# Performance work log

Measured on AMD Instinct MI355X. Metric: run time of the kernel, lower is better.

## Reference

```python
"""Hybrid YOCO-style decoder trunk: RG-LRU layers (self-decoder) followed by forgetting-attention layers (cross-decoder).

Inputs:  x (BATCH, SEQ, D_MODEL) float32 residual stream, mem (BATCH, 256, D_MODEL) float32 memory tokens, plus weights.
Output:  (BATCH, SEQ, D_MODEL).
Layers 0..N_A-1 (mixer A): RMSNorm -> one combined projection [lru-x | lru-gate | mem-query] -> causal conv4 + RG-LRU (gelu gated)
  in parallel with 4-head memory cross-attention -> concat -> one output projection -> residual; RMSNorm -> PEER -> residual.
After the last A layer (including its PEER): one shared K / V / forget-gate projection of the stream (QK-normed keys,
  cumulative log forget gates), reused by every B layer.
Layers N_A..DEPTH-1 (mixer B): RMSNorm -> one combined projection [fox-query | mem-query] -> causal forgetting attention
  against the shared K/V in 128-query blocks, in parallel with memory cross-attention -> concat -> one output projection
  -> residual; RMSNorm -> PEER -> residual.
"""
import jax, jax.numpy as jnp
from jax import lax

D_MODEL = 2048
BATCH = 4
SEQ = 4096
DEPTH = 2

HEAD_DIM = 128
MIX_WIDTH = D_MODEL
MEM_WIDTH = D_MODEL // 4
N_MEM_HEADS = MEM_WIDTH // HEAD_DIM
N_MEM = 256
LRU_WIDTH = MIX_WIDTH - MEM_WIDTH
N_LRU_BLOCKS = LRU_WIDTH // HEAD_DIM
FOX_WIDTH = MIX_WIDTH - MEM_WIDTH
N_FOX_HEADS = FOX_WIDTH // HEAD_DIM
CONV_WIDTH = 4
LRU_C = 8.0
BLOCK_Q = 128
PEER_HEADS = 8
N_KEYS = 128
N_EXPERTS = N_KEYS * N_KEYS
PEER_TOPK = 16
D_QUERY = 256
PEER_HALF = D_QUERY // 2
PEER_CHUNK = 128
N_A_LAYERS = (DEPTH + 1) // 2
N_B_LAYERS = DEPTH // 2
RMS_EPS = 1e-6


def rmsnorm(x, g):
    xf = x.astype(jnp.float32)
    y = xf * lax.rsqrt(jnp.mean(xf * xf, axis=-1, keepdims=True) + RMS_EPS)
    return (y * g.astype(jnp.float32)).astype(x.dtype)


def causal_conv(x, w, b):
    c = x.shape[-1]
    y = lax.conv_general_dilated(x, w[:, None, :], window_strides=(1,), padding=((CONV_WIDTH - 1, 0),),
                                 dimension_numbers=('NWC', 'WIO', 'NWC'), feature_group_count=c)
    return y + b


def rg_lru(x, gate_w, gate_b, lam):
    b_, s_, c_ = x.shape
    xb = x.reshape(b_, s_, N_LRU_BLOCKS, HEAD_DIM)
    gates = (jnp.einsum('bsnc,ncg->bsng', xb, gate_w) + gate_b).astype(jnp.float32)
    r = jax.nn.sigmoid(gates[..., :HEAD_DIM]).reshape(b_, s_, c_)
    i = jax.nn.sigmoid(gates[..., HEAD_DIM:]).reshape(b_, s_, c_)
    log_a = -LRU_C * r * jax.nn.softplus(-lam.astype(jnp.float32))
    a = jnp.exp(log_a)
    u = jnp.sqrt(-jnp.expm1(2.0 * log_a)) * (i * x.astype(jnp.float32))

    def combine(left, right):
        a1, b1 = left
        a2, b2 = right
        return a1 * a2, a2 * b1 + b2

    _, h = lax.associative_scan(combine, (a, u), axis=1)
    return h.astype(x.dtype)


def mem_attention(qm, mem_n, w_kv, q_g, k_g):
    b_, s_, _ = qm.shape
    kv = mem_n @ w_kv
    k = rmsnorm(kv[..., :MEM_WIDTH].reshape(b_, N_MEM, N_MEM_HEADS, HEAD_DIM), k_g)
    v = kv[..., MEM_WIDTH:].reshape(b_, N_MEM, N_MEM_HEADS, HEAD_DIM)
    q = rmsnorm(qm.reshape(b_, s_, N_MEM_HEADS, HEAD_DIM), q_g)
    s = jnp.einsum('bshd,bmhd->bhsm', q, k).astype(jnp.float32) * (HEAD_DIM ** -0.5)
    p = jax.nn.softmax(s, axis=-1)
    o = jnp.einsum('bhsm,bmhd->bshd', p.astype(v.dtype), v)
    return o.reshape(b_, s_, MEM_WIDTH)


def shared_kv(x, norm_g, w_kvf, b_f, k_g):
    b_, s_, _ = x.shape
    z = rmsnorm(x, norm_g) @ w_kvf
    k = rmsnorm(z[..., :FOX_WIDTH].reshape(b_, s_, N_FOX_HEADS, HEAD_DIM), k_g)
    v = z[..., FOX_WIDTH:2 * FOX_WIDTH].reshape(b_, s_, N_FOX_HEADS, HEAD_DIM)
    log_f = jax.nn.log_sigmoid((z[..., 2 * FOX_WIDTH:] + b_f).astype(jnp.float32))
    c = jnp.cumsum(log_f, axis=1).transpose(0, 2, 1)
    return k, v, c


def forgetting_attention(q, k, v, c):
    b_, s_, h_, d_ = q.shape
    n_blocks = s_ // BLOCK_Q
    qb = q.reshape(b_, n_blocks, BLOCK_Q, h_, d_).transpose(1, 0, 2, 3, 4)
    cb = c.reshape(b_, h_, n_blocks, BLOCK_Q).transpose(2, 0, 1, 3)
    key_pos = jnp.arange(s_)

    def one_block(args):
        qi, ci, blk = args
        s = jnp.einsum('bqhd,bkhd->bhqk', qi, k).astype(jnp.float32) * (HEAD_DIM ** -0.5)
        s = s + ci[..., :, None] - c[:, :, None, :]
        q_pos = blk * BLOCK_Q + jnp.arange(BLOCK_Q)
        mask = key_pos[None, :] <= q_pos[:, None]
        s = jnp.where(mask, s, -jnp.inf)
        p = jax.nn.softmax(s, axis=-1)
        return jnp.einsum('bhqk,bkhd->bqhd', p.astype(v.dtype), v)

    out = lax.map(one_block, (qb, cb, jnp.arange(n_blocks)))
    return out.transpose(1, 0, 2, 3, 4).reshape(b_, s_, h_ * d_)


def peer(h, w_q, subkeys, u, v):
    b_, s_, d_ = h.shape
    t_ = b_ * s_
    hf = h.reshape(t_, d_)
    q = (hf @ w_q).reshape(t_, PEER_HEADS, 2, PEER_HALF)
    scores = jnp.einsum('thpc,hpkc->thpk', q, subkeys).astype(jnp.float32)
    top_s, top_i = lax.top_k(scores, PEER_TOPK)
    cand_s = top_s[:, :, 0, :, None] + top_s[:, :, 1, None, :]
    cand_i = top_i[:, :, 0, :, None] * N_KEYS + top_i[:, :, 1, None, :]
    best_s, best_j = lax.top_k(cand_s.reshape(t_, PEER_HEADS, PEER_TOPK * PEER_TOPK), PEER_TOPK)
    idx = jnp.take_along_axis(cand_i.reshape(t_, PEER_HEADS, PEER_TOPK * PEER_TOPK), best_j, axis=-1)
    g = jax.nn.softmax(best_s, axis=-1).astype(h.dtype)
    n_sel = PEER_HEADS * PEER_TOPK
    n_chunks = t_ // PEER_CHUNK

    def one_chunk(args):
        xc, ic, gc = args
        act = jax.nn.gelu(jnp.einsum('ced,cd->ce', u[ic], xc))
        return jnp.einsum('ce,ced->cd', gc * act, v[ic])

    out = lax.map(one_chunk, (hf.reshape(n_chunks, PEER_CHUNK, d_),
                              idx.reshape(n_chunks, PEER_CHUNK, n_sel),
                              g.reshape(n_chunks, PEER_CHUNK, n_sel)))
    return out.reshape(b_, s_, d_)


def setup_inputs(seed: int = 0) -> dict:
    key = jax.random.key(seed)
    ks = jax.random.split(key, 32)
    f32 = jnp.float32
    nrm = lambda k, shape, scale: jax.random.normal(k, shape, f32) * scale
    gain = lambda k, shape: 1.0 + 0.02 * jax.random.normal(k, shape, f32)
    a0 = jax.random.uniform(ks[8], (N_A_LAYERS, LRU_WIDTH), f32, 0.9, 0.999) ** (1.0 / LRU_C)
    return {
        "x": nrm(ks[0], (BATCH, SEQ, D_MODEL), 1.0),
        "mem": nrm(ks[1], (BATCH, N_MEM, D_MODEL), 1.0),
        "a_norm_g": gain(ks[2], (N_A_LAYERS, D_MODEL)),
        "a_w_in": nrm(ks[3], (N_A_LAYERS, D_MODEL, 2 * LRU_WIDTH + MEM_WIDTH), D_MODEL ** -0.5),
        "a_conv_w": nrm(ks[4], (N_A_LAYERS, CONV_WIDTH, LRU_WIDTH), CONV_WIDTH ** -0.5),
        "a_conv_b": nrm(ks[5], (N_A_LAYERS, LRU_WIDTH), 0.02),
        "a_gate_w": nrm(ks[6], (N_A_LAYERS, N_LRU_BLOCKS, HEAD_DIM, 2 * HEAD_DIM), HEAD_DIM ** -0.5),
        "a_gate_b": nrm(ks[7], (N_A_LAYERS, N_LRU_BLOCKS, 2 * HEAD_DIM), 0.02),
        "a_lambda": jnp.log(a0) - jnp.log1p(-a0),
        "a_w_out": nrm(ks[9], (N_A_LAYERS, MIX_WIDTH, D_MODEL), MIX_WIDTH ** -0.5),
        "s_norm_g": gain(ks[10], (D_MODEL,)),
        "s_w_kvf": nrm(ks[11], (D_MODEL, 2 * FOX_WIDTH + N_FOX_HEADS), D_MODEL ** -0.5),
        "s_b_f": 2.0 + 0.5 * jax.random.normal(ks[12], (N_FOX_HEADS,), f32),
        "s_k_norm_g": gain(ks[13], (HEAD_DIM,)),
        "b_norm_g": gain(ks[14], (N_B_LAYERS, D_MODEL)),
        "b_w_in": nrm(ks[15], (N_B_LAYERS, D_MODEL, FOX_WIDTH + MEM_WIDTH), D_MODEL ** -0.5),
        "b_q_norm_g": gain(ks[16], (N_B_LAYERS, HEAD_DIM)),
        "b_w_out": nrm(ks[17], (N_B_LAYERS, MIX_WIDTH, D_MODEL), MIX_WIDTH ** -0.5),
        "m_norm_g": gain(ks[18], (DEPTH, D_MODEL)),
        "m_w_kv": nrm(ks[19], (DEPTH, D_MODEL, 2 * MEM_WIDTH), D_MODEL ** -0.5),
        "m_q_norm_g": gain(ks[20], (DEPTH, HEAD_DIM)),
        "m_k_norm_g": gain(ks[21], (DEPTH, HEAD_DIM)),
        "p_norm_g": gain(ks[22], (DEPTH, D_MODEL)),
        "p_w_q": nrm(ks[23], (DEPTH, D_MODEL, PEER_HEADS * D_QUERY), D_MODEL ** -0.5),
        "p_subkeys": nrm(ks[24], (DEPTH, PEER_HEADS, 2, N_KEYS, PEER_HALF), PEER_HALF ** -0.5),
        "p_u": nrm(ks[25], (DEPTH, N_EXPERTS, D_MODEL), D_MODEL ** -0.5),
        "p_v": nrm(ks[26], (DEPTH, N_EXPERTS, D_MODEL), (PEER_HEADS * PEER_TOPK) ** -0.5),
    }


def reference(x, mem, a_norm_g, a_w_in, a_conv_w, a_conv_b, a_gate_w, a_gate_b, a_lambda, a_w_out,
              s_norm_g, s_w_kvf, s_b_f, s_k_norm_g, b_norm_g, b_w_in, b_q_norm_g, b_w_out,
              m_norm_g, m_w_kv, m_q_norm_g, m_k_norm_g, p_norm_g, p_w_q, p_subkeys, p_u, p_v):
    b_, s_, _ = x.shape
    k_sh = v_sh = c_sh = None
    for layer in range(DEPTH):
        mem_n = rmsnorm(mem, m_norm_g[layer])
        if layer < N_A_LAYERS:
            i = layer
            z = rmsnorm(x, a_norm_g[i]) @ a_w_in[i]
            xb = causal_conv(z[..., :LRU_WIDTH], a_conv_w[i], a_conv_b[i])
            yb = z[..., LRU_WIDTH:2 * LRU_WIDTH]
            qm = z[..., 2 * LRU_WIDTH:]
            main = rg_lru(xb, a_gate_w[i], a_gate_b[i], a_lambda[i]) * jax.nn.gelu(yb)
            w_out = a_w_out[i]
        else:
            if layer == N_A_LAYERS:
                k_sh, v_sh, c_sh = shared_kv(x, s_norm_g, s_w_kvf, s_b_f, s_k_norm_g)
            j = layer - N_A_LAYERS
            z = rmsnorm(x, b_norm_g[j]) @ b_w_in[j]
            q = rmsnorm(z[..., :FOX_WIDTH].reshape(b_, s_, N_FOX_HEADS, HEAD_DIM), b_q_norm_g[j])
            qm = z[..., FOX_WIDTH:]
            main = forgetting_attention(q, k_sh, v_sh, c_sh)
            w_out = b_w_out[j]
        mo = mem_attention(qm, mem_n, m_w_kv[layer], m_q_norm_g[layer], m_k_norm_g[layer])
        x = x + jnp.concatenate([main, mo], axis=-1) @ w_out
        x = x + peer(rmsnorm(x, p_norm_g[layer]), p_w_q[layer], p_subkeys[layer], p_u[layer], p_v[layer])
    return x
```

## Files before the change

kernel.hip:

```cpp
#include <hip/hip_runtime.h>
#include <hip/hip_cooperative_groups.h>
#include <cstdio>
#include <cstdint>
namespace cg = cooperative_groups;

#define LAS __attribute__((address_space(3)))
#define GAS __attribute__((address_space(1)))
typedef unsigned short bf16_t;
typedef short bf16x8 __attribute__((ext_vector_type(8)));
typedef short s16x4 __attribute__((ext_vector_type(4)));
typedef float f32x4 __attribute__((ext_vector_type(4)));
typedef float f32x2 __attribute__((ext_vector_type(2)));
typedef float f32x16 __attribute__((ext_vector_type(16)));
typedef unsigned u32x4 __attribute__((ext_vector_type(4)));
typedef unsigned u32x2 __attribute__((ext_vector_type(2)));
typedef _Float16 h2 __attribute__((ext_vector_type(2)));

constexpr int NB = 4, SEQ = 4096, T = NB * SEQ, DM = 2048, LRU = 1536, MEMW = 512, NMEM = 256, NH = 12, HD = 128;
constexpr int NIN0 = 3584, NL1 = 5120, NEXP = 16384, NMROW = NB * NMEM;
constexpr float EPS = 1e-6f;
constexpr int NTHREADS = 512, NWAVES = 8;

constexpr size_t MiB = 1u << 20;
constexpr size_t O_CTL = 0;
// ... 861 lines not shown
#pragma unroll
    for (int i = 0; i < 16; ++i) { auto r = __builtin_amdgcn_permlane32_swap((unsigned)key[15 - i], (unsigned)key[15 - i], false, false);
        const int pk = hi ? (int)r[0] : (int)r[1]; top[i] = max(key[i], pk); }
    bitonic_merge16_desc(top);
}
__device__ __forceinline__ void step_topk(Frame& F, LAS unsigned char* lds, int layer) {
    const GAS bf16_t* q16 = (const GAS bf16_t*)(F.ws + O_Q16); const GAS bf16_t* subk = (const GAS bf16_t*)(F.ws + O_SUBK) + (size_t)layer * 16 * 128 * 128;
    GAS int* IDX = (GAS int*)(F.ws + O_IDX); GAS float* GW = (GAS float*)(F.ws + O_GW);
    LAS int* scr = (LAS int*)(lds + F.wave * 16384) + F.lane * 33;
    const int r32 = F.lane & 31, hi = F.lane >> 5;
    for (int task = F.gw; task < (T / 32) * 8; task += F.ngw) {
        const int tb = task >> 3, h = task & 7; const int tok = tb * 32 + r32;
        const GAS bf16_t* qrow = q16 + (size_t)tok * DM + h * 256;
        int ta[16], tb16[16];
        subkey_top16(qrow, subk + (size_t)(h * 2 + 0) * 128 * 128, r32, hi, ta);
        subkey_top16(qrow + 128, subk + (size_t)(h * 2 + 1) * 128 * 128, r32, hi, tb16);
        float va[16], vb[16];
#pragma unroll
        for (int i = 0; i < 16; ++i) { va[i] = __int_as_float(ta[i] & ~127); vb[i] = __int_as_float(tb16[i] & ~127) - KOFF; scr[i] = 127 - (ta[i] & 127); scr[16 + i] = 127 - (tb16[i] & 127); }
        int c2[32]; int n = 0;
#pragma unroll
        for (int i = 0; i < 16; ++i)
#pragma unroll
            for (int j = 0; j < 16; ++j) if ((i + 1) * (j + 1) <= 16) { const int k = (__float_as_int(va[i] + vb[j]) & ~255) | (255 - (i * 16 + j));
                if ((n & 1) == 0) c2[n >> 1] = k; else c2[n >> 1] = hi ? k : c2[n >> 1];
                ++n; }
#pragma unroll
        for (int i = 25; i < 32; ++i) c2[i] = (int)0x80000000;
        top16_of_32(c2);
        { int mg[16];
#pragma unroll
          for (int i = 0; i < 16; ++i) { auto r = __builtin_amdgcn_permlane32_swap((unsigned)c2[15 - i], (unsigned)c2[15 - i], false, false);
              const int pk = hi ? (int)r[0] : (int)r[1]; mg[i] = max(c2[i], pk); }
          bitonic_merge16_desc(mg);
#pragma unroll
          for (int i = 0; i < 16; ++i) c2[i] = mg[i]; }
        asm volatile("s_waitcnt lgkmcnt(0)" ::: "memory");
        float sv[16], ex[16]; int ev[16]; float Z = 0.f;
#pragma unroll
        for (int r = 0; r < 16; ++r) { const int flat = 255 - (c2[r] & 255); sv[r] = __int_as_float(c2[r] & ~255); ev[r] = scr[flat >> 4] * 128 + scr[16 + (flat & 15)]; }
#pragma unroll
        for (int r = 0; r < 16; ++r) { ex[r] = fast_exp(sv[r] - sv[0]); Z += ex[r]; }
        const float iz = 1.f / Z;
        GAS int* ip = IDX + (size_t)tok * 128 + h * 16 + hi * 8; GAS float* gp = GW + (size_t)tok * 128 + h * 16 + hi * 8;
        int eo[8]; float go[8];
#pragma unroll
        for (int j = 0; j < 8; ++j) { eo[j] = hi ? ev[8 + j] : ev[j]; go[j] = (hi ? ex[8 + j] : ex[j]) * iz; }
        *(GAS u32x4*)ip = (u32x4){(unsigned)eo[0], (unsigned)eo[1], (unsigned)eo[2], (unsigned)eo[3]}; *(GAS u32x4*)(ip + 4) = (u32x4){(unsigned)eo[4], (unsigned)eo[5], (unsigned)eo[6], (unsigned)eo[7]};
        *(GAS f32x4*)gp = (f32x4){go[0], go[1], go[2], go[3]}; *(GAS f32x4*)(gp + 4) = (f32x4){go[4], go[5], go[6], go[7]};
        asm volatile("s_waitcnt lgkmcnt(0)" ::: "memory");
    }
}
__device__ __forceinline__ h2 as_h2(unsigned w) { return __builtin_bit_cast(h2, w); }
#define F4(W, s) __builtin_amdgcn_cvt_scalef32_pk_f16_fp4((W), 1.0f, (s))
#define H2F(us) ((float)__builtin_bit_cast(_Float16, (unsigned short)(us)))
__device__ __forceinline__ float sum8(float v) { v += dppf<0xB1>(v); v += dppf<0x4E>(v); v += dppf<0x141>(v); return v; }
__device__ __forceinline__ void step_upass(Frame& F, int layer, int G, LAS unsigned char* lds) {
    typedef pg8::v8i_t v8i_t;
    const int s = blockIdx.x & 7, wk = (blockIdx.x >> 3) * NWAVES + F.wave, nwk = (G >> 3) * NWAVES;
    const GAS unsigned char* UN = F.ws + O_TAB + (size_t)(layer * 2) * TAB_ONE + (size_t)s * NEXP * 128;
    const GAS int* IDX = (const GAS int*)(F.ws + O_IDX); const GAS bf16_t* xs = (const GAS bf16_t*)(F.ws + O_XS16) + s * 256;
    GAS _Float16* part = (GAS _Float16*)(F.ws + O_PART) + (size_t)s * T * 128;
    unsigned lo = (unsigned)F.lane; asm volatile("" : "+v"(lo));
    const unsigned j = lo >> 3, p = lo & 7, c = lo & 15, kq = lo >> 4;
    LAS unsigned char* img = lds + F.wave * 16384; LAS unsigned char* xrow = lds + 131072 + F.wave * 256;
    LAS unsigned char* wrp = img + j * 128 + ((p ^ j) << 4);
    const LAS unsigned char* rd0 = img + c * 128 + ((kq ^ (c & 7)) << 4);
    const LAS unsigned char* rd1 = img + c * 128 + (((4 + kq) ^ (c & 7)) << 4);
    const int tlast = wk + ((T - 1 - wk) / nwk) * nwk;
#define U_LOADID(ID, t_, q_) do { const int tt_ = (t_) <= tlast ? (t_) : tlast; _Pragma("unroll") for (int b = 0; b < 4; ++b) ID[b] = IDX[(size_t)tt_ * 128 + (q_) * 32 + 8 * b + j]; } while (0)
#define U_LOADX(t_) do { const int tt_ = (t_) <= tlast ? (t_) : tlast; xn = *(const GAS u32x2*)(xs + (size_t)tt_ * DM + lo * 4); } while (0)
#define U_ISSUE(UB, ID) do { _Pragma("unroll") for (int b = 0; b < 4; ++b) UB[b] = *(const GAS u32x4*)(UN + (unsigned)(ID[b] * 128 + (int)p * 16)); } while (0)
#define U_WRITE(UB, q_) do { _Pragma("unroll") for (int b = 0; b < 4; ++b) *(LAS u32x4*)(wrp + (4 * (q_) + b) * 1024) = UB[b]; } while (0)
#define U_MM(g0) do { u32x4 a0[4], a1[4]; _Pragma("unroll") for (int g = 0; g < 4; ++g) { a0[g] = *(const LAS u32x4*)(rd0 + ((g0) + g) * 2048); a1[g] = *(const LAS u32x4*)(rd1 + ((g0) + g) * 2048); } \
        _Pragma("unroll") for (int g = 0; g < 4; ++g) { \
            f32x4 c_ = __builtin_amdgcn_mfma_scale_f32_16x16x128_f8f6f4((v8i_t){(int)a0[g].x, (int)a0[g].y, (int)a0[g].z, (int)a0[g].w, 0, 0, 0, 0}, bop0, zero4, 4, 0, 0, 127, 0, 127); \
            acc[(g0) + g] = __builtin_amdgcn_mfma_scale_f32_16x16x128_f8f6f4((v8i_t){(int)a1[g].x, (int)a1[g].y, (int)a1[g].z, (int)a1[g].w, 0, 0, 0, 0}, bop1, c_, 4, 0, 0, 127, 0, 127); } } while (0)
    int idA[4], idB[4]; u32x4 u0[4], u1[4], u2[4], u3[4]; u32x2 xc, xn;
    U_LOADID(idA, wk, 0); U_LOADID(idB, wk, 1); U_LOADX(wk);
    U_ISSUE(u0, idA); U_LOADID(idA, wk, 2);
    U_ISSUE(u1, idB); U_LOADID(idB, wk, 3);
    U_ISSUE(u2, idA); U_LOADID(idA, wk + nwk, 0);
    xc = xn;
    for (int t = wk; t < T; t += nwk) {
        U_ISSUE(u3, idB); U_LOADID(idB, t + nwk, 1); U_LOADX(t + nwk);
        const float x0 = bf_lo(xc.x), x1 = bf_hi(xc.x), x2 = bf_lo(xc.y), x3 = bf_hi(xc.y);
        const float amax = wave_max(fmaxf(fmaxf(fabsf(x0), fabsf(x1)), fmaxf(fabsf(x2), fabsf(x3))));
        const float sc = fmaxf(amax, 1e-20f) * (1.f / 448.f), qs = __builtin_amdgcn_rcpf(sc);
        { int pk = __builtin_amdgcn_cvt_pk_fp8_f32(x0 * qs, x1 * qs, 0, false); pk = __builtin_amdgcn_cvt_pk_fp8_f32(x2 * qs, x3 * qs, pk, true); *(LAS int*)(xrow + lo * 4) = pk; }
        U_WRITE(u0, 0);
        U_ISSUE(u0, idA); U_LOADID(idA, t + nwk, 2);
        U_WRITE(u1, 1);
        U_ISSUE(u1, idB); U_LOADID(idB, t + nwk, 3);
        U_WRITE(u2, 2);
        U_ISSUE(u2, idA); U_LOADID(idA, t + 2 * nwk, 0);
        U_WRITE(u3, 3);
        v8i_t bop0, bop1;
        { const u32x4 b00 = *(const LAS u32x4*)(xrow + kq * 16), b01 = *(const LAS u32x4*)(xrow + 64 + kq * 16), b10 = *(const LAS u32x4*)(xrow + 128 + kq * 16), b11 = *(const LAS u32x4*)(xrow + 192 + kq * 16);
          bop0 = (v8i_t){(int)b00.x, (int)b00.y, (int)b00.z, (int)b00.w, (int)b01.x, (int)b01.y, (int)b01.z, (int)b01.w};
          bop1 = (v8i_t){(int)b10.x, (int)b10.y, (int)b10.z, (int)b10.w, (int)b11.x, (int)b11.y, (int)b11.z, (int)b11.w}; }
        const f32x4 zero4 = {0.f, 0.f, 0.f, 0.f};
        f32x4 acc[8];
        U_MM(0); U_MM(4);
        f32x4 o = acc[0];
#pragma unroll
        for (int m = 1; m < 8; ++m) o = ((c & 7) == (unsigned)m) ? acc[m] : o;
        { const h2 o0 = {(_Float16)(o[0] * sc), (_Float16)(o[1] * sc)}, o1 = {(_Float16)(o[2] * sc), (_Float16)(o[3] * sc)};
          __builtin_nontemporal_store((u32x2){__builtin_bit_cast(unsigned, o0), __builtin_bit_cast(unsigned, o1)}, (GAS u32x2*)(part + (size_t)t * 128 + 16 * (c & 7) + 4 * kq)); }
        xc = xn;
    }
#undef U_LOADID
#undef U_LOADX
#undef U_ISSUE
#undef U_WRITE
#undef U_MM
}
__device__ __forceinline__ void step_peer_reduce(Frame& F, int layer) {
    const GAS _Float16* part = (const GAS _Float16*)(F.ws + O_PART); const GAS float* GW = (const GAS float*)(F.ws + O_GW); const GAS int* IDX = (const GAS int*)(F.ws + O_IDX);
    const GAS float* rowss = (const GAS float*)(F.ws + O_ROWSS); GAS unsigned char* W8 = F.ws + O_W8;
    const GAS unsigned char* SU = F.ws + O_TAB + (size_t)(layer * 2) * TAB_ONE + TAB_NIB; const GAS unsigned char* SV = SU + TAB_ONE;
    constexpr int NIT = T * 2;
    struct SA { int id; float gw, rs; float p[8]; }; struct SB { u32x4 su, sv; };
#define RA(X, it_) do { const int ii_ = (it_) < NIT ? (it_) : NIT - 1; const size_t i_ = (size_t)ii_ * 64 + F.lane; X.id = IDX[i_]; X.gw = GW[i_]; X.rs = rowss[(size_t)(ii_ >> 1) * 32 + (F.lane & 31)]; \
        _Pragma("unroll") for (int s = 0; s < 8; ++s) X.p[s] = (float)part[(size_t)s * T * 128 + i_]; } while (0)
#define RB(Y, X) do { Y.su = *(const GAS u32x4*)(SU + (size_t)X.id * 16); Y.sv = *(const GAS u32x4*)(SV + (size_t)X.id * 16); } while (0)
#define RC(X, Y, it_) do { if ((it_) < NIT) { const size_t i_ = (size_t)(it_) * 64 + F.lane; const float r = rsqrtf(wave_sum(X.rs) * (0.5f / DM) + EPS); float d = 0.f; \
        _Pragma("unroll") for (int s = 0; s < 8; ++s) d += X.p[s] * (float)__builtin_bit_cast(_Float16, (unsigned short)(Y.su[s >> 1] >> (16 * (s & 1)))); \
        const float w = X.gw * gelu_tanh(d * r) * 256.f; \
        _Pragma("unroll") for (int s = 0; s < 8; ++s) { const float ws = w * (float)__builtin_bit_cast(_Float16, (unsigned short)(Y.sv[s >> 1] >> (16 * (s & 1)))); \
            W8[(size_t)s * T * 128 + i_] = (unsigned char)(__builtin_amdgcn_cvt_pk_fp8_f32(ws, 0.f, 0, false) & 0xff); } } } while (0)
    SA a0, a1, a2; SB b0, b1;
    RA(a0, F.gw); RA(a1, F.gw + F.ngw); RB(b0, a0);
    for (int it = F.gw; it < NIT; it += F.ngw) {
        RA(a2, it + 2 * F.ngw); RB(b1, a1);
        RC(a0, b0, it);
        a0 = a1; a1 = a2; b0 = b1;
    }
#undef RA
#undef RB
#undef RC
}
__device__ __forceinline__ void step_vpass(Frame& F, int layer, int G, bool dry, LAS unsigned char* lds) {
    typedef pg8::v8i_t v8i_t;
    const int s = blockIdx.x & 7, wk = (blockIdx.x >> 3) * NWAVES + F.wave, nwk = (G >> 3) * NWAVES;
    const GAS unsigned char* VN = F.ws + O_TAB + (size_t)(layer * 2 + 1) * TAB_ONE + (size_t)s * NEXP * 128;
    const GAS int* IDX = (const GAS int*)(F.ws + O_IDX); const GAS unsigned char* W8 = F.ws + O_W8 + (size_t)s * T * 128;
    GAS bf16_t* xs = (GAS bf16_t*)(F.ws + O_XS16); GAS float* rsp = (GAS float*)(F.ws + O_RSP);
    unsigned lo = (unsigned)F.lane; asm volatile("" : "+v"(lo));
    const unsigned j = lo >> 3, p = lo & 7, c = lo & 15, kq = lo >> 4;
    LAS unsigned char* img = lds + F.wave * 16384;
    LAS unsigned char* wrp = img + j * 128 + ((p ^ j) << 4);
    const unsigned rdrow = (unsigned)(size_t)img + (32 * kq + c) * 128, csw = (c & 7) << 4;
    const int tlast = wk + ((T - 1 - wk) / nwk) * nwk;
#define V_LOADID(ID, t_, q_) do { const int tt_ = (t_) <= tlast ? (t_) : tlast; _Pragma("unroll") for (int b = 0; b < 4; ++b) ID[b] = IDX[(size_t)tt_ * 128 + (q_) * 32 + 8 * b + j]; } while (0)
#define V_LOADW(t_) do { const int tt_ = (t_) <= tlast ? (t_) : tlast; wn0 = *(const GAS u32x4*)(W8 + (size_t)tt_ * 128 + kq * 16); wn1 = *(const GAS u32x4*)(W8 + (size_t)tt_ * 128 + 64 + kq * 16); } while (0)
#define V_ISSUE(VB, ID) do { _Pragma("unroll") for (int b = 0; b < 4; ++b) VB[b] = *(const GAS u32x4*)(VN + (unsigned)(ID[b] * 128 + (int)p * 16)); } while (0)
#define V_WRITE(VB, q_) do { _Pragma("unroll") for (int b = 0; b < 4; ++b) *(LAS u32x4*)(wrp + (4 * (q_) + b) * 1024) = VB[b]; } while (0)
#define TR4(dst, va, off) asm volatile("ds_read_b64_tr_b4 %0, %1 offset:%2" : "=&v"(dst) : "v"(va), "i"(off) : "memory")
#define V_MM(cc) do { const unsigned va0 = rdrow + (((cc) << 4) ^ csw), va1 = rdrow + ((((cc) + 1) << 4) ^ csw); u32x2 t00, t01, t10, t11, t20, t21, t30, t31; \
        TR4(t00, va0, 0); TR4(t01, va0, 2048); TR4(t10, va0, 8); TR4(t11, va0, 2056); TR4(t20, va1, 0); TR4(t21, va1, 2048); TR4(t30, va1, 8); TR4(t31, va1, 2056); \
        asm volatile("s_waitcnt lgkmcnt(0)" ::: "memory"); __builtin_amdgcn_sched_barrier(0); \
        acc[2 * (cc)] = __builtin_amdgcn_mfma_scale_f32_16x16x128_f8f6f4((v8i_t){(int)t00.x, (int)t00.y, (int)t01.x, (int)t01.y, 0, 0, 0, 0}, bop, zero4, 4, 0, 0, 127, 0, 119); \
        acc[2 * (cc) + 1] = __builtin_amdgcn_mfma_scale_f32_16x16x128_f8f6f4((v8i_t){(int)t10.x, (int)t10.y, (int)t11.x, (int)t11.y, 0, 0, 0, 0}, bop, zero4, 4, 0, 0, 127, 0, 119); \
        acc[2 * (cc) + 2] = __builtin_amdgcn_mfma_scale_f32_16x16x128_f8f6f4((v8i_t){(int)t20.x, (int)t20.y, (int)t21.x, (int)t21.y, 0, 0, 0, 0}, bop, zero4, 4, 0, 0, 127, 0, 119); \
        acc[2 * (cc) + 3] = __builtin_amdgcn_mfma_scale_f32_16x16x128_f8f6f4((v8i_t){(int)t30.x, (int)t30.y, (int)t31.x, (int)t31.y, 0, 0, 0, 0}, bop, zero4, 4, 0, 0, 127, 0, 119); } while (0)
    int idA[4], idB[4]; u32x4 v0[4], v1[4], v2[4], v3[4]; u32x4 w0, w1, wn0, wn1;
    V_LOADID(idA, wk, 0); V_LOADID(idB, wk, 1); V_LOADW(wk);
    V_ISSUE(v0, idA); V_LOADID(idA, wk, 2);
    V_ISSUE(v1, idB); V_LOADID(idB, wk, 3);
    V_ISSUE(v2, idA); V_LOADID(idA, wk + nwk, 0);
    w0 = wn0; w1 = wn1;
    for (int t = wk; t < T; t += nwk) {
        V_ISSUE(v3, idB); V_LOADID(idB, t + nwk, 1); V_LOADW(t + nwk);
        GAS bf16_t* xb = xs + (size_t)t * DM + s * 256 + c * 16 + kq * 4;
        f32x4 x2; { const u32x2 w = *(const GAS u32x2*)xb; x2 = (f32x4){bf_lo(w.x), bf_hi(w.x), bf_lo(w.y), bf_hi(w.y)}; }
        V_WRITE(v0, 0);
        V_ISSUE(v0, idA); V_LOADID(idA, t + nwk, 2);
        V_WRITE(v1, 1);
        V_ISSUE(v1, idB); V_LOADID(idB, t + nwk, 3);
        V_WRITE(v2, 2);
        V_ISSUE(v2, idA); V_LOADID(idA, t + 2 * nwk, 0);
        V_WRITE(v3, 3);
        const v8i_t bop = {(int)w0.x, (int)w0.y, (int)w0.z, (int)w0.w, (int)w1.x, (int)w1.y, (int)w1.z, (int)w1.w};
        const f32x4 zero4 = {0.f, 0.f, 0.f, 0.f};
        f32x4 acc[16];
        V_MM(0); V_MM(2); V_MM(4); V_MM(6);
        f32x4 o = acc[0];
#pragma unroll
        for (int m = 1; m < 16; ++m) o = (c == (unsigned)m) ? acc[m] : o;
        x2 += o;
        if (layer == 1 && !dry) __builtin_nontemporal_store(x2, (GAS f32x4*)(F.out + (size_t)t * DM + s * 256 + c * 16 + kq * 4));
        if (layer == 0 && !dry) {
            { u32x2 ow; ow.x = cvtpk(x2[0], x2[1]); ow.y = cvtpk(x2[2], x2[3]); __builtin_nontemporal_store(ow, (GAS u32x2*)xb); }
            const float sst = wave_sum((x2[0] * x2[0] + x2[1] * x2[1]) + (x2[2] * x2[2] + x2[3] * x2[3]));
            if (lo == 0) rsp[(size_t)t * 8 + s] = sst;
        }
        w0 = wn0; w1 = wn1;
    }
#undef V_LOADID
#undef V_LOADW
#undef V_ISSUE
#undef V_WRITE
#undef TR4
#undef V_MM
}
#undef F4
#undef H2F
__device__ __forceinline__ void step_logf(Frame& F, LAS unsigned char* lds) {
    const GAS bf16_t* xs = (const GAS bf16_t*)(F.ws + O_XS16); const GAS float* rsp = (const GAS float*)(F.ws + O_RSP); GAS float* logf = (GAS float*)(F.ws + O_LOGF);
    const GAS float* wf = (const GAS float*)(F.ws + O_WF); LAS float* wl = (LAS float*)lds;
    for (int i = F.tid; i < NH * DM / 4; i += NTHREADS) *(LAS f32x4*)(wl + 4 * i) = *(const GAS f32x4*)(wf + 4 * i);
    __syncthreads();
    const int tlast = F.gw + ((T - 1 - F.gw) / F.ngw) * F.ngw;
    unsigned lo = (unsigned)F.lane; asm volatile("" : "+v"(lo));
#define LF_LOAD(W, Q, t_) do { const int tt_ = (t_) <= tlast ? (t_) : tlast; _Pragma("unroll") for (int c = 0; c < 8; ++c) W[c] = *(const GAS u32x2*)(xs + (size_t)tt_ * DM + c * 256 + lo * 4); Q = lo < 8 ? rsp[(size_t)tt_ * 8 + lo] : 0.f; } while (0)
    u32x2 w[8], wn[8]; float q, qn;
    LF_LOAD(w, q, F.gw);
    for (int t = F.gw; t < T; t += F.ngw) {
        LF_LOAD(wn, qn, t + F.ngw);
        asm volatile("" : "+v"(lo));
        const float r1 = rsqrtf(wave_sum(q) * (1.f / DM) + EPS);
        float mine = 0.f;
#pragma unroll 2
        for (int h = 0; h < NH; ++h) { float d = 0.f;
#pragma unroll
            for (int c = 0; c < 8; ++c) { const f32x4 g = *(const LAS f32x4*)(wl + h * DM + c * 256 + lo * 4);
                d += (bf_lo(w[c].x) * g[0] + bf_hi(w[c].x) * g[1]) + (bf_lo(w[c].y) * g[2] + bf_hi(w[c].y) * g[3]); }
            d = wave_sum(d); mine = (lo == (unsigned)h) ? d : mine; }
        if (lo < (unsigned)NH) { const float z = mine * r1 + F.in(I_SBF)[lo];
            logf[((size_t)(t / SEQ) * NH + lo) * SEQ + (t % SEQ)] = fminf(z, 0.f) - log1p_pos(fast_exp(-fabsf(z))); }
#pragma unroll
        for (int c = 0; c < 8; ++c) w[c] = wn[c];
        q = qn;
    }
#undef LF_LOAD
    __syncthreads();
}

#define XB_TMO      128
#define XB_XCNT(j)  (256  + 64 * (j))
#define XB_XSUB(j)  (1280 + 64 * (j))
#define XB_XGEN(j)  (2304 + 64 * (j))
#define XB_TOP      3328
#define XB_TOPGEN   3392
#define XCD_BAR_WORDS 3456
#define XB_SPIN_CAP (1u << 20)
__device__ __forceinline__ unsigned xb_ld(unsigned* p)              { return __hip_atomic_load(p, __ATOMIC_RELAXED, __HIP_MEMORY_SCOPE_AGENT); }
__device__ __forceinline__ unsigned xb_add(unsigned* p, unsigned v) { return __hip_atomic_fetch_add(p, v, __ATOMIC_RELAXED, __HIP_MEMORY_SCOPE_AGENT); }
__device__ __forceinline__ unsigned xb_xcc_id() { return (unsigned)__builtin_amdgcn_s_getreg((3 << 11) | 20) & 0xFu; }
#define XB_SPIN(cond, bar) do { unsigned _sp = 0; while (cond) { __builtin_amdgcn_s_sleep(1); \
    if ((++_sp & 255u) == 0u) { if (xb_ld(&(bar)[XB_TMO])) break; if (_sp > XB_SPIN_CAP) { atomicAdd(&(bar)[XB_TMO], 1u); break; } } } } while (0)
struct XcdBarrier { unsigned* bar; unsigned x; volatile LAS unsigned* st; };
__device__ __forceinline__ XcdBarrier xcd_barrier_post(unsigned* bar, volatile LAS unsigned* st) {
    XcdBarrier b; b.bar = bar; b.x = xb_xcc_id(); b.st = st;
    if (threadIdx.x == 0) (void)xb_add(&bar[XB_XCNT(b.x)], 1u);
    return b;
}
__device__ __forceinline__ void xcd_barrier_complete(unsigned* bar, unsigned x, unsigned& nloc, unsigned& nx) {
    const unsigned G = gridDim.x * gridDim.y * gridDim.z;
    unsigned sum, cnt, mine, sp = 0u;
    for (;;) {
        sum = 0u; cnt = 0u; mine = 0u;
#pragma unroll
        for (unsigned j = 0; j < 16; ++j) { const unsigned c = xb_ld(&bar[XB_XCNT(j)]); sum += c; cnt += (c > 0u) ? 1u : 0u; mine = (j == x) ? c : mine; }
        if (sum == G) break;
        __builtin_amdgcn_s_sleep(1);
        if ((++sp & 255u) == 0u) { if (xb_ld(&bar[XB_TMO])) break; if (sp > XB_SPIN_CAP) { atomicAdd(&bar[XB_TMO], 1u); break; } }
    }
    nloc = mine > 0u ? mine : 1u; nx = cnt > 0u ? cnt : 1u;
}
__device__ __forceinline__ void xcd_barrier(const XcdBarrier& b, int wave_s) {
    asm volatile("s_waitcnt vmcnt(0)" ::: "memory");
    __syncthreads();
    int ln_; asm volatile("v_mbcnt_lo_u32_b32 %0, -1, 0\n\tv_mbcnt_hi_u32_b32 %0, -1, %0" : "=v"(ln_));
    if (wave_s == 0 && ln_ == 0) {
        unsigned* bar = b.bar;
        __builtin_amdgcn_s_waitcnt(0);
        unsigned nloc = b.st[0], nx = b.st[1];
        if (nloc == 0u) { xcd_barrier_complete(bar, b.x, nloc, nx); b.st[0] = nloc; b.st[1] = nx; }
        const unsigned old = xb_add(&bar[XB_XSUB(b.x)], 1u);
        const unsigned gen = old / nloc;
        if (old + 1u == (gen + 1u) * nloc) {
            __builtin_amdgcn_fence(__ATOMIC_RELEASE, "agent");
            asm volatile("s_waitcnt vmcnt(0)" ::: "memory");
            const unsigned og = xb_add(&bar[XB_TOP], 1u);
            const unsigned tg = og / nx;
            if (og + 1u == (tg + 1u) * nx) xb_add(&bar[XB_TOPGEN], 1u);
            else XB_SPIN(xb_ld(&bar[XB_TOPGEN]) == tg, bar);
            __builtin_amdgcn_fence(__ATOMIC_ACQUIRE, "agent");
            xb_add(&bar[XB_XGEN(b.x)], 1u);
            asm volatile("s_waitcnt vmcnt(0)" ::: "memory");
        } else {
            XB_SPIN(xb_ld(&bar[XB_XGEN(b.x)]) == gen, bar);
            __builtin_amdgcn_fence(__ATOMIC_ACQUIRE, "agent");
            asm volatile("s_waitcnt vmcnt(0)" ::: "memory");
        }
    }
    __syncthreads();
}

constexpr int CONV1_SPLIT = 2 * 4608;
constexpr int BAR_LDS_OFF = 147456 - 64;
constexpr int LDS_BYTES = 147456;
enum { ST_PROLOGUE = 0, ST_G_IN0, ST_G_MKV0, ST_G_MKV1, ST_CONV, ST_G_GATE, ST_A_MEM0, ST_SCAN1, ST_SCAN2, ST_G_OUT0, ST_G_PQ0, ST_TOPK0, ST_UPASS0, ST_PRED0, ST_VPASS0,
       ST_G_L1, ST_CPREFIX, ST_A_FOX, ST_A_MEM1, ST_G_OUT1, ST_G_PQ1, ST_TOPK1, ST_UPASS1, ST_PRED1, ST_VPASS1, N_STEPS };
constexpr unsigned SYNC_AFTER = (1u << ST_PROLOGUE) | (1u << ST_G_MKV1) | (1u << ST_CONV) | (1u << ST_A_MEM0) | (1u << ST_SCAN1) | (1u << ST_SCAN2) | (1u << ST_G_OUT0) | (1u << ST_G_PQ0) |
                                (1u << ST_TOPK0) | (1u << ST_UPASS0) | (1u << ST_PRED0) | (1u << ST_VPASS0) | (1u << ST_G_L1) | (1u << ST_CPREFIX) | (1u << ST_A_MEM1) | (1u << ST_G_OUT1) | (1u << ST_G_PQ1) | (1u << ST_TOPK1) | (1u << ST_UPASS1) | (1u << ST_PRED1);
constexpr unsigned GEMM_STEPS = (1u << ST_G_IN0) | (1u << ST_G_MKV0) | (1u << ST_G_MKV1) | (1u << ST_G_GATE) | (1u << ST_G_OUT0) | (1u << ST_G_PQ0) | (1u << ST_G_L1) | (1u << ST_G_OUT1) | (1u << ST_G_PQ1);
constexpr unsigned ATTN_STEPS = (1u << ST_A_MEM0) | (1u << ST_A_FOX) | (1u << ST_A_MEM1);

struct Args { const float* in[N_IN]; float* out; unsigned char* ws; int lo, hi; };

__global__ void __launch_bounds__(NTHREADS, 2) yoco_fwd(Args args) {
    extern __shared__ __attribute__((aligned(16))) unsigned char lds[];
    volatile LAS unsigned* bst = (volatile LAS unsigned*)((LAS unsigned char*)lds + BAR_LDS_OFF);
    if (threadIdx.x == 0) { bst[0] = 0u; bst[1] = 0u; }
    __syncthreads();
    const XcdBarrier gbar = xcd_barrier_post((unsigned*)(args.ws + O_CTL), bst);
    const int G = gridDim.x;
    const int wave_s = __builtin_amdgcn_readfirstlane(threadIdx.x >> 6);
#ifndef DUP_MASK
#define DUP_MASK 0u
#endif
    for (int st = args.lo; st < args.hi; ++st) {
      const int nrep = ((DUP_MASK >> st) & 1u) ? 2 : 1;
      for (int rep = 0; rep < nrep; ++rep) {
        unsigned char* ws0 = args.ws; asm volatile("" : "+s"(ws0));
        GAS unsigned char* ws = (GAS unsigned char*)ws0;
#define LANE_ID(v) asm volatile("v_mbcnt_lo_u32_b32 %0, -1, 0\n\tv_mbcnt_hi_u32_b32 %0, -1, %0" : "=v"(v))
#define MAKE_TID(v) do { LANE_ID(v); v += wave_s * 64; } while (0)
#define MAKE_FRAME(F) Frame F; F.ws = ws; F.in_ = args.in; F.out = (GAS float*)args.out; { int t0_; MAKE_TID(t0_); F.tid = t0_; } F.lane = F.tid & 63; F.wave = wave_s; \
        F.gw = blockIdx.x * NWAVES + F.wave; F.ngw = gridDim.x * NWAVES; F.gtid = blockIdx.x * NTHREADS + F.tid; F.ngt = gridDim.x * NTHREADS
        if (st == ST_G_L1) { MAKE_FRAME(F); step_logf(F, (LAS unsigned char*)lds); }
        if ((GEMM_STEPS >> st) & 1u) {
            pg8::Gemm g; Epi E; E.ws = ws; E.resid = nullptr; E.outf = nullptr; E.o16 = nullptr; E.ssq = nullptr; E.gate_b = nullptr; int shift = 0;
            switch (st) {
            case ST_G_IN0:  g = {(const GAS bf16_t*)(ws + O_XS16), (const GAS bf16_t*)(ws + O_WIN0), T, NIN0, DM, DM, DM, 0}; E.mode = EM_IN0; break;
            case ST_G_MKV0: g = {(const GAS bf16_t*)(ws + O_MEMN), (const GAS bf16_t*)(ws + O_WMKV), NMROW, 1024, DM, DM, DM, 0}; E.mode = EM_MKV; E.o16 = (GAS bf16_t*)(ws + O_MKV); E.ssq = (GAS float*)(ws + O_MKSS); shift = 128; break;
            case ST_G_MKV1: g = {(const GAS bf16_t*)(ws + O_MEMN) + (size_t)NMROW * DM, (const GAS bf16_t*)(ws + O_WMKV) + (size_t)1024 * DM, NMROW, 1024, DM, DM, DM, 0}; E.mode = EM_MKV;
                            E.o16 = (GAS bf16_t*)(ws + O_MKV) + (size_t)NMROW * NL1; E.ssq = (GAS float*)(ws + O_MKSS) + NMROW * 112; shift = 144; break;
            case ST_G_GATE: g = {(const GAS bf16_t*)(ws + O_XC), (const GAS bf16_t*)(ws + O_WGATE), T, 12 * 256, 128, LRU, 128, 128}; E.mode = EM_GATE; E.gate_b = (const GAS float*)args.in[I_AGATEB]; break;
            case ST_G_OUT0: g = {(const GAS bf16_t*)(ws + O_CAT), (const GAS bf16_t*)(ws + O_WOUT0), T, DM, DM, DM, DM, 0}; E.mode = EM_RES; E.resid = (const GAS float*)args.in[I_X]; E.outf = (GAS float*)args.out; break;
            case ST_G_PQ0:  g = {(const GAS bf16_t*)(ws + O_XS16), (const GAS bf16_t*)(ws + O_WQ0), T, DM, DM, DM, DM, 0}; E.mode = EM_PQ; E.o16 = (GAS bf16_t*)(ws + O_Q16); break;
            case ST_G_L1:   g = {(const GAS bf16_t*)(ws + O_XS16), (const GAS bf16_t*)(ws + O_WL1), T, NL1, DM, DM, DM, 0}; E.mode = EM_L1; break;
            case ST_G_OUT1: g = {(const GAS bf16_t*)(ws + O_CAT), (const GAS bf16_t*)(ws + O_WOUT1), T, DM, DM, DM, DM, 0}; E.mode = EM_RES; E.resid = nullptr; break;
            default:        g = {(const GAS bf16_t*)(ws + O_XS16), (const GAS bf16_t*)(ws + O_WQ1), T, DM, DM, DM, DM, 0}; E.mode = EM_PQ; E.o16 = (GAS bf16_t*)(ws + O_Q16); break;
            }
            pg8::StaticOrder S; S.init(g.M, g.N, G, (int)((blockIdx.x + G - shift) % G));
#ifndef DIS_GEMM
            { int tg_; MAKE_TID(tg_);
              pg8::gemm_phase<Epi, false>((LAS unsigned char*)lds, g, S, E, tg_); }
#endif
            if (st == ST_G_MKV1 && blockIdx.x >= 160) { MAKE_FRAME(F); convert_tables(F, 1, 0, CONV1_SPLIT, (blockIdx.x - 160) * NWAVES + F.wave, (G - 160) * NWAVES); }
        } else if ((ATTN_STEPS >> st) & 1u) {
            const int nun = st == ST_A_FOX ? 3 : 1;
            for (int ui = 0; ui < nun; ++ui) {
                att::BlockRef r;
                if (st == ST_A_FOX) {
                    const int i = blockIdx.x, x = i & 15, bh = (i >> 4) + 16 * ui, qb = ui == 0 ? x : (ui == 1 ? 15 - x : ((x * 5 + 3) & 15));
                    const int b = bh / NH, h = bh % NH; const size_t row0 = (size_t)b * SEQ + qb * 256;
                    const GAS bf16_t* z = (const GAS bf16_t*)(ws + O_ZL1);
                    r.Q = z + row0 * NL1 + 3072 + h * 128; r.K = z + (size_t)b * SEQ * NL1 + h * 128; r.V = z + (size_t)b * SEQ * NL1 + 1536 + h * 128;
                    r.O = (GAS bf16_t*)(ws + O_CAT) + row0 * DM + h * 128;
                    const GAS float* ss = (const GAS float*)(ws + O_SSL1);
                    r.qss = ss + row0 * 112 + (12 + h) * 4; r.kss = ss + (size_t)b * SEQ * 112 + h * 4; r.cc = (const GAS float*)(ws + O_CC) + (size_t)bh * SEQ; r.gg = (const GAS float*)(ws + O_GG) + 384;
                    r.P0 = qb * 256; r.skv = SEQ;
                } else {
                    const int l = st == ST_A_MEM0 ? 0 : 1; const int i = blockIdx.x, qblk = i >> 2, h = i & 3, b = qblk >> 4; const size_t row0 = (size_t)qblk * 256;
                    r.Q = (const GAS bf16_t*)(ws + O_ZL1) + row0 * NL1 + 4608 + h * 128; r.qss = (const GAS float*)(ws + O_SSL1) + row0 * 112 + (24 + h) * 4;
                    const GAS bf16_t* kv = (const GAS bf16_t*)(ws + O_MKV) + ((size_t)l * NMROW + b * NMEM) * NL1;
                    r.K = kv + h * 128; r.V = kv + 512 + h * 128; r.kss = (const GAS float*)(ws + O_MKSS) + ((size_t)l * NMROW + b * NMEM) * 112 + h * 4;
                    r.O = (GAS bf16_t*)(ws + O_CAT) + row0 * DM + LRU + h * 128; r.cc = nullptr; r.gg = (const GAS float*)(ws + O_GG) + 128 * (1 + l);
                    r.P0 = SEQ; r.skv = NMEM;
                }
                att::Seam S;
                int tid_u; MAKE_TID(tid_u);
#ifndef DIS_ATTN
                if (st == ST_A_FOX) { att::attn_prime(r, (char*)lds, S, tid_u); att::attn_block(r, (char*)lds, S, tid_u); }
                else att::mem_attn_unit(r, (char*)lds, tid_u);
#endif
            }
        } else {
            MAKE_FRAME(F);
            switch (st) {
#ifndef DIS_MISC
            case ST_PROLOGUE: step_prologue(F, (LAS unsigned char*)lds); break;
            case ST_CONV: step_conv(F); break;
            case ST_SCAN1: step_scan1(F); break;
            case ST_SCAN2: step_scan2(F); break;
#endif
#ifndef DIS_TOPK
            case ST_TOPK0: step_topk(F, (LAS unsigned char*)lds, 0); break;
            case ST_TOPK1: step_topk(F, (LAS unsigned char*)lds, 1); break;
#endif
#ifndef DIS_GATHER
            case ST_UPASS0: step_upass(F, 0, G, (LAS unsigned char*)lds); break;
            case ST_UPASS1: step_upass(F, 1, G, (LAS unsigned char*)lds); break;
            case ST_PRED0: step_peer_reduce(F, 0); break;
            case ST_PRED1: step_peer_reduce(F, 1); break;
            case ST_VPASS0: step_vpass(F, 0, G, rep + 1 < nrep, (LAS unsigned char*)lds); break;
            case ST_VPASS1: step_vpass(F, 1, G, rep + 1 < nrep, (LAS unsigned char*)lds); break;
#endif
#ifndef DIS_MISC
            case ST_CPREFIX: step_cprefix(F, (LAS unsigned char*)lds); convert_tables(F, 1, G > 160 ? CONV1_SPLIT : 0, 2 * NEXP, F.gw, F.ngw); break;
#endif
            default: break;
            }
        }
        if (rep + 1 < nrep) xcd_barrier(gbar, wave_s);
      }
        if (((SYNC_AFTER >> st) & 1u) && st + 1 < args.hi) xcd_barrier(gbar, wave_s);
    }
}

#ifndef N_LAUNCH_MODE
#define N_LAUNCH_MODE 1
#endif
extern "C" void kernel_launch(void* const* d_in, const int* in_sizes, int n_in, void* d_out, int out_size, void* d_ws, size_t ws_size, hipStream_t stream) {
    static int grid = 0;
    if (grid == 0) {
        if (n_in != N_IN || in_sizes[0] != T * DM || out_size != T * DM || ws_size < WS_END) {
            fprintf(stderr, "kernel_launch: unexpected shapes (n_in %d, in0 %d, out %d, ws %zu, need %zu)\n", n_in, n_in > 0 ? in_sizes[0] : -1, out_size, ws_size, (size_t)WS_END); grid = -1; return; }
        int dev = 0, cus = 0, per_cu = 0;
        hipGetDevice(&dev); hipDeviceGetAttribute(&cus, hipDeviceAttributeMultiprocessorCount, dev);
        hipFuncSetAttribute((const void*)yoco_fwd, hipFuncAttributeMaxDynamicSharedMemorySize, LDS_BYTES);
        hipOccupancyMaxActiveBlocksPerMultiprocessor(&per_cu, (const void*)yoco_fwd, NTHREADS, LDS_BYTES);
        if (per_cu < 1) { fprintf(stderr, "kernel_launch: occupancy query says %d blocks per CU\n", per_cu); grid = -1; return; }
        grid = cus - cus % 8;
        (void)hipGetLastError();
    }
    if (grid < 0) return;
    Args a{};
    for (int i = 0; i < N_IN; ++i) a.in[i] = (const float*)d_in[i];
    a.out = (float*)d_out; a.ws = (unsigned char*)d_ws;
    if (hipMemsetAsync((char*)d_ws + O_CTL, 0, 65536, stream) != hipSuccess) { fprintf(stderr, "kernel_launch: memset of the barrier words failed\n"); return; }
    if (N_LAUNCH_MODE == 1) {
        a.lo = 0; a.hi = N_STEPS;
        hipLaunchKernelGGL(yoco_fwd, dim3(grid), dim3(NTHREADS), LDS_BYTES, stream, a);
        hipError_t e = hipPeekAtLastError();
        if (e != hipSuccess) fprintf(stderr, "launch failed: %s (grid %d)\n", hipGetErrorString(e), grid);
    } else {
        int lo = 0;
        for (int s = 0; s < N_STEPS; ++s) {
            if (((SYNC_AFTER >> s) & 1u) || s == N_STEPS - 1) {
                a.lo = lo; a.hi = s + 1; lo = s + 1;
                void* params[] = {&a};
                hipError_t e = hipLaunchCooperativeKernel((const void*)yoco_fwd, dim3(grid), dim3(NTHREADS), params, LDS_BYTES, stream);
                if (e != hipSuccess) { fprintf(stderr, "launch failed: %s\n", hipGetErrorString(e)); break; }
            }
        }
    }
}
```

Baseline: 2.522 ms.

## Fuse forget-gate partial dot products into layer-0 PEER value pass epilogue

The per-token forget-gate projection (12 heads over the full stream) moves out of the separate logf step. Each slice of the layer-0 PEER value pass now computes partial head dot products from its fp32 output slice, using an LDS copy of the gate weights, and writes them to a scratch buffer. The logf step then only sums the 8 partials, applies the RMS scale, bias and log-sigmoid, so it no longer re-reads the bf16 stream or loads the full gate matrix into LDS. The trade-off is extra register pressure and DPP reductions inside the value-pass loop, plus a new scratch buffer. The dots now use unrounded fp32 values instead of the bf16-rounded stream, which slightly changes the numerics.

Measured after the change: 2.516 ms. No clear change (-0.3%).

```diff
diff --git a/kernel.hip b/kernel.hip
--- a/kernel.hip
+++ b/kernel.hip
@@ -1037,6 +1037,10 @@
     LAS unsigned char* wrp = img + j * 128 + ((p ^ j) << 4);
     const unsigned rdrow = (unsigned)(size_t)img + (32 * kq + c) * 128, csw = (c & 7) << 4;
     const int tlast = wk + ((T - 1 - wk) / nwk) * nwk;
+    LAS float* wfl = (LAS float*)(lds + 131072); GAS float* logfp = (GAS float*)(F.ws + O_LOGFP);
+    if (layer == 0) { const GAS float* wf = (const GAS float*)(F.ws + O_WF) + s * 256;
+        for (int i = F.tid; i < NH * 64; i += NTHREADS) *(LAS f32x4*)(wfl + (i >> 6) * 256 + (i & 63) * 4) = *(const GAS f32x4*)(wf + (size_t)(i >> 6) * DM + (i & 63) * 4);
+        __syncthreads(); }
 #define V_LOADID(ID, t_, q_) do { const int tt_ = (t_) <= tlast ? (t_) : tlast; _Pragma("unroll") for (int b = 0; b < 4; ++b) ID[b] = IDX[(size_t)tt_ * 128 + (q_) * 32 + 8 * b + j]; } while (0)
 #define V_LOADW(t_) do { const int tt_ = (t_) <= tlast ? (t_) : tlast; wn0 = *(const GAS u32x4*)(W8 + (size_t)tt_ * 128 + kq * 16); wn1 = *(const GAS u32x4*)(W8 + (size_t)tt_ * 128 + 64 + kq * 16); } while (0)
 #define V_ISSUE(VB, ID) do { _Pragma("unroll") for (int b = 0; b < 4; ++b) VB[b] = *(const GAS u32x4*)(VN + (unsigned)(ID[b] * 128 + (int)p * 16)); } while (0)
@@ -1080,6 +1084,28 @@
             const float sst = wave_sum((x2[0] * x2[0] + x2[1] * x2[1]) + (x2[2] * x2[2] + x2[3] * x2[3]));
             if (lo == 0) rsp[(size_t)t * 8 + s] = sst;
         }
+        if (layer == 0) {
+            f32x4 gw[NH];
+#pragma unroll
+            for (int h = 0; h < NH; ++h) gw[h] = *(const LAS f32x4*)(wfl + h * 256 + c * 16 + kq * 4);
+            __builtin_amdgcn_sched_barrier(0);
+            float ph[NH];
+#pragma unroll
+            for (int h = 0; h < NH; ++h) ph[h] = (x2[0] * gw[h][0] + x2[1] * gw[h][1]) + (x2[2] * gw[h][2] + x2[3] * gw[h][3]);
+#pragma unroll
+            for (int h = 0; h < NH; ++h) ph[h] += dppf<0xB1>(ph[h]);
+#pragma unroll
+            for (int h = 0; h < NH; ++h) ph[h] += dppf<0x4E>(ph[h]);
+#pragma unroll
+            for (int h = 0; h < NH; ++h) ph[h] += dppf<0x141>(ph[h]);
+#pragma unroll
+            for (int h = 0; h < NH; ++h) ph[h] += dppf<0x140>(ph[h]);
+            float sel = 0.f;
+#pragma unroll
+            for (int h = 0; h < NH; ++h) sel = (c == (unsigned)h) ? ph[h] : sel;
+            sel = xsum16(sel); sel = xsum32(sel);
+            if (lo < (unsigned)NH && !dry) logfp[((size_t)t * 8 + s) * NH + lo] = sel;
+        }
         w0 = wn0; w1 = wn1;
     }
 #undef V_LOADID
@@ -1091,35 +1117,21 @@
 }
 #undef F4
 #undef H2F
-__device__ __forceinline__ void step_logf(Frame& F, LAS unsigned char* lds) {
-    const GAS bf16_t* xs = (const GAS bf16_t*)(F.ws + O_XS16); const GAS float* rsp = (const GAS float*)(F.ws + O_RSP); GAS float* logf = (GAS float*)(F.ws + O_LOGF);
-    const GAS float* wf = (const GAS float*)(F.ws + O_WF); LAS float* wl = (LAS float*)lds;
-    for (int i = F.tid; i < NH * DM / 4; i += NTHREADS) *(LAS f32x4*)(wl + 4 * i) = *(const GAS f32x4*)(wf + 4 * i);
-    __syncthreads();
-    const int tlast = F.gw + ((T - 1 - F.gw) / F.ngw) * F.ngw;
+__device__ __forceinline__ void step_logf(Frame& F) {
+    const GAS float* lp = (const GAS float*)(F.ws + O_LOGFP); const GAS float* rsp = (const GAS float*)(F.ws + O_RSP); GAS float* logf = (GAS float*)(F.ws + O_LOGF);
     unsigned lo = (unsigned)F.lane; asm volatile("" : "+v"(lo));
-#define LF_LOAD(W, Q, t_) do { const int tt_ = (t_) <= tlast ? (t_) : tlast; _Pragma("unroll") for (int c = 0; c < 8; ++c) W[c] = *(const GAS u32x2*)(xs + (size_t)tt_ * DM + c * 256 + lo * 4); Q = lo < 8 ? rsp[(size_t)tt_ * 8 + lo] : 0.f; } while (0)
-    u32x2 w[8], wn[8]; float q, qn;
-    LF_LOAD(w, q, F.gw);
-    for (int t = F.gw; t < T; t += F.ngw) {
-        LF_LOAD(wn, qn, t + F.ngw);
-        asm volatile("" : "+v"(lo));
-        const float r1 = rsqrtf(wave_sum(q) * (1.f / DM) + EPS);
-        float mine = 0.f;
-#pragma unroll 2
-        for (int h = 0; h < NH; ++h) { float d = 0.f;
-#pragma unroll
-            for (int c = 0; c < 8; ++c) { const f32x4 g = *(const LAS f32x4*)(wl + h * DM + c * 256 + lo * 4);
-                d += (bf_lo(w[c].x) * g[0] + bf_hi(w[c].x) * g[1]) + (bf_lo(w[c].y) * g[2] + bf_hi(w[c].y) * g[3]); }
-            d = wave_sum(d); mine = (lo == (unsigned)h) ? d : mine; }
-        if (lo < (unsigned)NH) { const float z = mine * r1 + F.in(I_SBF)[lo];
-            logf[((size_t)(t / SEQ) * NH + lo) * SEQ + (t % SEQ)] = fminf(z, 0.f) - log1p_pos(fast_exp(-fabsf(z))); }
-#pragma unroll
-        for (int c = 0; c < 8; ++c) w[c] = wn[c];
-        q = qn;
-    }
-#undef LF_LOAD
-    __syncthreads();
+    const unsigned h = lo & 15, g = lo >> 4; const unsigned hh = h < (unsigned)NH ? h : 0u;
+    for (int t0 = F.gw * 4; t0 < T; t0 += F.ngw * 4) {
+        const int t = t0 + (int)g;
+        float pz[8]; f32x4 q0, q1;
+#pragma unroll
+        for (int s = 0; s < 8; ++s) pz[s] = lp[((size_t)t * 8 + s) * NH + hh];
+        q0 = *(const GAS f32x4*)(rsp + (size_t)t * 8); q1 = *(const GAS f32x4*)(rsp + (size_t)t * 8 + 4);
+        const float z0 = ((pz[0] + pz[1]) + (pz[2] + pz[3])) + ((pz[4] + pz[5]) + (pz[6] + pz[7]));
+        const float r1 = rsqrtf(((q0[0] + q0[1]) + (q0[2] + q0[3]) + (q1[0] + q1[1]) + (q1[2] + q1[3])) * (1.f / DM) + EPS);
+        if (h < (unsigned)NH) { const float z = z0 * r1 + F.in(I_SBF)[h];
+            logf[((size_t)(t / SEQ) * NH + h) * SEQ + (t % SEQ)] = fminf(z, 0.f) - log1p_pos(fast_exp(-fabsf(z))); }
+    }
 }
 
 #define XB_TMO      128
@@ -1216,7 +1228,7 @@
 #define MAKE_TID(v) do { LANE_ID(v); v += wave_s * 64; } while (0)
 #define MAKE_FRAME(F) Frame F; F.ws = ws; F.in_ = args.in; F.out = (GAS float*)args.out; { int t0_; MAKE_TID(t0_); F.tid = t0_; } F.lane = F.tid & 63; F.wave = wave_s; \
         F.gw = blockIdx.x * NWAVES + F.wave; F.ngw = gridDim.x * NWAVES; F.gtid = blockIdx.x * NTHREADS + F.tid; F.ngt = gridDim.x * NTHREADS
-        if (st == ST_G_L1) { MAKE_FRAME(F); step_logf(F, (LAS unsigned char*)lds); }
+        if (st == ST_G_L1) { MAKE_FRAME(F); step_logf(F); }
         if ((GEMM_STEPS >> st) & 1u) {
             pg8::Gemm g; Epi E; E.ws = ws; E.resid = nullptr; E.outf = nullptr; E.o16 = nullptr; E.ssq = nullptr; E.gate_b = nullptr; int shift = 0;
             switch (st) {
```
